# Optimization experiments

Hardware: AMD Instinct MI355X
Metric: run time of the kernel (lower is better)

The kernel has to match this reference:

```python
import functools
import jax
import jax.numpy as jnp
from jax import lax

D_MODEL = 1024
BATCH = 4
SEQ = 8192
DEPTH = 1
DEC_BATCH = 128
DEC_SEQ = 8
PAST_LEN = 16384
PAGE_SIZE = 128

MLA_HEADS = 8
MLA_NOPE = 64
ROPE_DIM = 32
MLA_V = 64
Q_RANK = 256
KV_RANK = 128
RW_HEADS = 8
RW_HEAD_DIM = 64
RW_DIM = RW_HEADS * RW_HEAD_DIM
D_WLORA = 64
D_ALORA = 64
D_GLORA = 128
RW_COLS = 3 * RW_DIM + D_WLORA + D_ALORA + D_GLORA
D_MIX = MLA_HEADS * MLA_V + RW_DIM
IN_COLS = Q_RANK + KV_RANK + ROPE_DIM + RW_COLS
D_FF = 2816
ROPE_BASE = 10000.0
Q_BLOCK = 128
SM_SCALE = (MLA_NOPE + ROPE_DIM) ** -0.5
ALPHA = (2 * DEPTH) ** 0.25
BETA = (8 * DEPTH) ** -0.25
NEG = -1e30
LN_EPS = 1e-5
RMS_EPS = 1e-6
GN_EPS = 64e-5


def _layernorm(x, g, b):
    xf = x.astype(jnp.float32)
    mu = jnp.mean(xf, -1, keepdims=True)
    var = jnp.mean(jnp.square(xf - mu), -1, keepdims=True)
    return ((xf - mu) * lax.rsqrt(var + LN_EPS) * g + b).astype(x.dtype)


def _rmsnorm(x, g):
    xf = x.astype(jnp.float32)
    return (xf * lax.rsqrt(jnp.mean(jnp.square(xf), -1, keepdims=True) + RMS_EPS) * g).astype(x.dtype)


def _swiglu(x, w_gate, w_up, w_down):
    return (jax.nn.silu(x @ w_gate) * (x @ w_up)) @ w_down


def _rope_tables(pos):
    inv = ROPE_BASE ** (-jnp.arange(0, ROPE_DIM, 2, dtype=jnp.float32) / ROPE_DIM)
    ang = pos[:, None] * inv[None, :]
    return jnp.cos(ang), jnp.sin(ang)


def _rope(x, cos, sin):
    xf = x.astype(jnp.float32)
    x1, x2 = jnp.split(xf, 2, axis=-1)
    return jnp.concatenate([x1 * cos - x2 * sin, x1 * sin + x2 * cos], axis=-1).astype(x.dtype)


def _mla_scores(q_lat, q_rope, ckv, krope):
    return (jnp.einsum('bqhr,bkr->bhqk', q_lat, ckv)
            + jnp.einsum('bqhp,bkp->bhqk', q_rope, krope)) * SM_SCALE


def _prompt_attend(q_lat, q_rope, ckv, krope):
    B, S, H, R = q_lat.shape
    qb = min(Q_BLOCK, S)
    nb = S // qb
    ckv_f = ckv.astype(jnp.float32)
    kr_f = krope.astype(jnp.float32)
    ql = q_lat.astype(jnp.float32).reshape(B, nb, qb, H, R).transpose(1, 0, 2, 3, 4)
    qr = q_rope.astype(jnp.float32).reshape(B, nb, qb, H, ROPE_DIM).transpose(1, 0, 2, 3, 4)
    kpos = jnp.arange(S)

    def block(args):
        i, q_i, qr_i = args
        qpos = i * qb + jnp.arange(qb)
        s = _mla_scores(q_i, qr_i, ckv_f, kr_f)
        s = jnp.where((qpos[:, None] >= kpos[None, :])[None, None], s, NEG)
        p = jax.nn.softmax(s, axis=-1)
        return jnp.einsum('bhqk,bkr->bqhr', p, ckv_f)

    o = lax.map(block, (jnp.arange(nb), ql, qr))
    return o.transpose(1, 0, 2, 3, 4).reshape(B, S, H, R).astype(q_lat.dtype)


def _online_update(carry, s, vals):
    m, l, acc = carry
    m_new = jnp.maximum(m, jnp.max(s, axis=-1))
    corr = jnp.exp(m - m_new)
    p = jnp.exp(s - m_new[..., None])
    l = l * corr + jnp.sum(p, axis=-1)
    acc = acc * corr[..., None] + jnp.einsum('bhqk,bkr->bhqr', p, vals)
    return (m_new, l, acc)


def _sample_attend(q_lat, q_rope, ckv_new, kr_new, cache_ckv, cache_krope, page_table):
    B, Q, H, R = q_lat.shape
    qf = q_lat.astype(jnp.float32)
    qr = q_rope.astype(jnp.float32)
    init = (jnp.full((B, H, Q), NEG, jnp.float32), jnp.zeros((B, H, Q), jnp.float32),
            jnp.zeros((B, H, Q, R), jnp.float32))

    def body(carry, pages):
        ckv_b = cache_ckv[pages].astype(jnp.float32)
        kr_b = cache_krope[pages].astype(jnp.float32)
        return _online_update(carry, _mla_scores(qf, qr, ckv_b, kr_b), ckv_b), None

    carry, _ = lax.scan(body, init, page_table.T)
    cn = ckv_new.astype(jnp.float32)
    s = _mla_scores(qf, qr, cn, kr_new.astype(jnp.float32))
    s = jnp.where(jnp.tril(jnp.ones((Q, Q), bool))[None, None], s, NEG)
    m, l, acc = _online_update(carry, s, cn)
    return (acc / l[..., None]).transpose(0, 2, 1, 3).astype(q_lat.dtype)


def _rwkv7_recurrence(state0, r, decay, k, v, a, b):
    def step(S, inp):
        r_t, w_t, k_t, v_t, a_t, b_t = inp
        sa = jnp.einsum('bhvk,bhk->bhv', S, a_t)
        S = S * w_t[:, :, None, :] + sa[..., None] * b_t[:, :, None, :] + v_t[..., None] * k_t[:, :, None, :]
        return S, jnp.einsum('bhvk,bhk->bhv', S, r_t)

    xs = tuple(jnp.moveaxis(t, 1, 0) for t in (r, decay, k, v, a, b))
    S, ys = lax.scan(step, state0, xs)
    return S, jnp.moveaxis(ys, 0, 1)


def _token_mixer(x, pos, shift_buf, wkv0, attend, w_in, q_norm_g, w_uq, kv_norm_g, w_uk, w_uv,
                 shift_mu, w0, w_lora_up, a0, a_lora_up, g_lora_up, k_k, k_a, r_k, lnx_g, lnx_b, w_out):
    B, S, _ = x.shape
    proj = x @ w_in
    c_q, c_kv, k_rope, rw = jnp.split(proj, [Q_RANK, Q_RANK + KV_RANK, Q_RANK + KV_RANK + ROPE_DIM], axis=-1)
    q = jnp.einsum('bsc,chd->bshd', _rmsnorm(c_q, q_norm_g), w_uq)
    q_nope, q_rope = q[..., :MLA_NOPE], q[..., MLA_NOPE:]
    ckv = _rmsnorm(c_kv, kv_norm_g)
    cos, sin = _rope_tables(pos)
    q_rope = _rope(q_rope, cos[:, None], sin[:, None])
    k_rope = _rope(k_rope, cos, sin)
    q_lat = jnp.einsum('bshn,rhn->bshr', q_nope, w_uk)
    o_lat = attend(q_lat, q_rope, ckv, k_rope)
    y_mla = jnp.einsum('bshr,rhv->bshv', o_lat, w_uv).reshape(B, S, MLA_HEADS * MLA_V)
    prev = jnp.concatenate([shift_buf[:, None].astype(rw.dtype), rw[:, :-1]], axis=1)
    rws = (rw + (prev - rw) * shift_mu).astype(jnp.float32)
    r, k, v, dw, da, dg = jnp.split(rws, [RW_DIM, 2 * RW_DIM, 3 * RW_DIM, 3 * RW_DIM + D_WLORA,
                                          3 * RW_DIM + D_WLORA + D_ALORA], axis=-1)
    w = -jax.nn.softplus(-(w0 + jnp.tanh(dw) @ w_lora_up)) - 0.5
    decay = jnp.exp(-jnp.exp(w))
    a = jax.nn.sigmoid(a0 + da @ a_lora_up)
    g = jax.nn.sigmoid(dg) @ g_lora_up

    def heads(t):
        return t.reshape(B, S, RW_HEADS, RW_HEAD_DIM)

    kk = heads(k * k_k)
    kk = kk / jnp.maximum(jnp.sqrt(jnp.sum(jnp.square(kk), -1, keepdims=True)), 1e-12)
    k = k * (1.0 + (a - 1.0) * k_a)
    r_h, k_h, v_h, a_h = heads(r), heads(k), heads(v), heads(a)
    wkv, o = _rwkv7_recurrence(wkv0.astype(jnp.float32), r_h, heads(decay), k_h, v_h, -kk, kk * a_h)
    mu = jnp.mean(o, -1, keepdims=True)
    var = jnp.mean(jnp.square(o - mu), -1, keepdims=True)
    o = (o - mu) * lax.rsqrt(var + GN_EPS) * lnx_g.reshape(RW_HEADS, RW_HEAD_DIM) + lnx_b.reshape(RW_HEADS, RW_HEAD_DIM)
    o = o + jnp.sum(r_h * k_h * r_k, axis=-1, keepdims=True) * v_h
    y_rw = (o.reshape(B, S, RW_DIM) * g).astype(x.dtype)
    y = jnp.concatenate([y_mla, y_rw], axis=-1) @ w_out
    return y, ckv, k_rope, wkv, rw[:, -1]


def _layer(x, pos, shift_buf, wkv0, attend, lp, mp):
    x = _layernorm(ALPHA * x + 0.5 * _swiglu(x, lp['ffa_w_gate'], lp['ffa_w_up'], lp['ffa_w_down']),
                   lp['ln1_g'], lp['ln1_b'])
    m, ckv, kr, wkv, buf = _token_mixer(x, pos, shift_buf, wkv0, attend, **mp)
    x = _layernorm(ALPHA * x + m, lp['ln2_g'], lp['ln2_b'])
    x = _layernorm(ALPHA * x + 0.5 * _swiglu(x, lp['ffb_w_gate'], lp['ffb_w_up'], lp['ffb_w_down']),
                   lp['ln3_g'], lp['ln3_b'])
    return x, ckv, kr, wkv, buf


def setup_inputs(seed: int = 0) -> dict:
    key = jax.random.key(seed)
    ks = iter(jax.random.split(key, 48))
    f32 = jnp.float32

    def nrm(shape, scale):
        return jax.random.normal(next(ks), shape, f32) * scale

    def gain(shape):
        return 1.0 + nrm(shape, 0.05)

    def bias(shape):
        return nrm(shape, 0.02)

    L = DEPTH
    n_pages = PAST_LEN // PAGE_SIZE
    n_used = DEC_BATCH * n_pages
    n_phys = n_used + n_used // 4
    page_table = jax.random.permutation(next(ks), n_phys)[:n_used].reshape(DEC_BATCH, n_pages).astype(jnp.int32)
    return {
        'x_prompt': nrm((BATCH, SEQ, D_MODEL), 1.0),
        'x_sample': nrm((DEC_BATCH, DEC_SEQ, D_MODEL), 1.0),
        'cache_ckv': nrm((L, n_phys, PAGE_SIZE, KV_RANK), 1.0),
        'cache_krope': nrm((L, n_phys, PAGE_SIZE, ROPE_DIM), 1.0),
        'state_wkv': nrm((L, DEC_BATCH, RW_HEADS, RW_HEAD_DIM, RW_HEAD_DIM), 0.3),
        'state_shift': nrm((L, DEC_BATCH, RW_COLS), 1.0),
        'page_table': page_table,
        'ln1_g': gain((L, D_MODEL)),
        'ln1_b': bias((L, D_MODEL)),
        'ffa_w_gate': nrm((L, D_MODEL, D_FF), D_MODEL ** -0.5),
        'ffa_w_up': nrm((L, D_MODEL, D_FF), D_MODEL ** -0.5),
        'ffa_w_down': nrm((L, D_FF, D_MODEL), BETA * D_FF ** -0.5),
        'w_in': nrm((L, D_MODEL, IN_COLS), D_MODEL ** -0.5),
        'q_norm_g': gain((L, Q_RANK)),
        'w_uq': nrm((L, Q_RANK, MLA_HEADS, MLA_NOPE + ROPE_DIM), Q_RANK ** -0.5),
        'kv_norm_g': gain((L, KV_RANK)),
        'w_uk': nrm((L, KV_RANK, MLA_HEADS, MLA_NOPE), KV_RANK ** -0.5),
        'w_uv': nrm((L, KV_RANK, MLA_HEADS, MLA_V), KV_RANK ** -0.5),
        'shift_mu': jax.random.uniform(next(ks), (L, RW_COLS), f32),
        'w0': -1.0 + nrm((L, RW_DIM), 0.5),
        'w_lora_up': nrm((L, D_WLORA, RW_DIM), D_WLORA ** -0.5),
        'a0': nrm((L, RW_DIM), 0.1),
        'a_lora_up': nrm((L, D_ALORA, RW_DIM), D_ALORA ** -0.5),
        'g_lora_up': nrm((L, D_GLORA, RW_DIM), D_GLORA ** -0.5),
        'k_k': 0.85 + nrm((L, RW_DIM), 0.05),
        'k_a': 1.0 + nrm((L, RW_DIM), 0.05),
        'r_k': nrm((L, RW_HEADS, RW_HEAD_DIM), 0.1),
        'lnx_g': gain((L, RW_DIM)),
        'lnx_b': bias((L, RW_DIM)),
        'w_out': nrm((L, D_MIX, D_MODEL), BETA * D_MIX ** -0.5),
        'ln2_g': gain((L, D_MODEL)),
        'ln2_b': bias((L, D_MODEL)),
        'ffb_w_gate': nrm((L, D_MODEL, D_FF), D_MODEL ** -0.5),
        'ffb_w_up': nrm((L, D_MODEL, D_FF), D_MODEL ** -0.5),
        'ffb_w_down': nrm((L, D_FF, D_MODEL), BETA * D_FF ** -0.5),
        'ln3_g': gain((L, D_MODEL)),
        'ln3_b': bias((L, D_MODEL)),
# ... rest of the reference not shown
```

## Files before the change

### kernel.hip

```cpp
#include <hip/hip_runtime.h>
#include <cstdio>
#include <cstdint>
namespace pg8 {
#define PG8_LAS __attribute__((address_space(3)))
typedef unsigned short bf16_t;
typedef short bf16x8 __attribute__((ext_vector_type(8)));
typedef float f32x4 __attribute__((ext_vector_type(4)));
typedef unsigned u32x4 __attribute__((ext_vector_type(4)));
constexpr int BM = 256, BK = 64, HALF = 128, HTB = HALF * BK * 2  , STAGE_BYTES = 8 * HTB, NXCD = 8, WGM = 8;

__host__ __device__ __forceinline__ int lds_byte(int r, int c) { const int st = (r >> 4) * 2 + (c >> 5), rr = r & 15, cc = c & 31, ob = rr * 64 + cc * 2; return st * 1024 + (ob ^ (((ob >> 9) & 1) << 5)); }
__host__ __device__ __forceinline__ void stage_rc(int b, int& R, int& C) { const int st = b / 1024, sb = b % 1024, swz = sb ^ (((sb >> 9) & 1) << 5); R = (st >> 1) * 16 + swz / 64; C = (st & 1) * 32 + (swz % 64) / 2; }
__host__ __device__ __forceinline__ int perm32(int rho) { const int n = rho >> 4, i = rho & 15; return 8 * (i >> 2) + 4 * n + (i & 3); }

struct Unit { int pm, pn, pk; };
struct Gemm { const bf16_t* A; const bf16_t* Bt; int M, N, K, ld; };

struct StaticOrder {
    int nM, nN, nwg, G, c;
    __host__ __device__ void init(int M, int N, int G_, int c_) { nM = M / BM; nN = N / BM; nwg = nM * nN; G = G_; c = c_; }
    __host__ __device__ bool next(int i, Unit& u) const {
        const long L = (long)i * G + c; if (L >= nwg) return false;
        int wgid = (int)L; { const int q = nwg / NXCD, r = nwg % NXCD, xcd = wgid % NXCD, off = wgid / NXCD; wgid = (xcd < r ? xcd * (q + 1) : r * (q + 1) + (xcd - r) * q) + off; }
        const int nig = WGM * nN, gid = wgid / nig, fm = gid * WGM, gsz = (nM - fm) < WGM ? (nM - fm) : WGM;
// ... 36 lines not shown
struct EpiResid {
    static constexpr bool PERM = false, AFTER_DRAIN = false;
    const float* base0; const float* base1; int split; float* Z; int ldc; float alpha, sc;
    __device__ __forceinline__ void operator()(const f32x4 (&acc)[2][2][4][2], const Unit& u, int wr, int wc, int fr, int fq) const {
        const int row0 = u.pm * BM + wr * 64 + fr, col0 = u.pn * BM + wc * 32 + 4 * fq;
        const float* bp = (u.pm * BM < split) ? base0 : base1 - (size_t)split * ldc;
#pragma unroll
        for (int ai = 0; ai < 2; ++ai)
#pragma unroll
            for (int m = 0; m < 4; ++m) {
                const size_t off = (size_t)(row0 + ai * HALF + m * 16) * ldc + col0;
#pragma unroll
                for (int bj = 0; bj < 2; ++bj)
#pragma unroll
                    for (int n = 0; n < 2; ++n) { const size_t o = off + bj * HALF + n * 16; const f32x4 b = *(const f32x4*)(bp + o); *(f32x4*)(Z + o) = b * alpha + acc[ai][bj][m][n] * sc; }
            }
    }
};
struct EpiF32 {
    static constexpr bool PERM = false, AFTER_DRAIN = false;
    float* O; int ldc;
    __device__ __forceinline__ void operator()(const f32x4 (&acc)[2][2][4][2], const Unit& u, int wr, int wc, int fr, int fq) const {
        const int row0 = u.pm * BM + wr * 64 + fr, col0 = u.pn * BM + wc * 32 + 4 * fq;
#pragma unroll
        for (int ai = 0; ai < 2; ++ai)
#pragma unroll
            for (int m = 0; m < 4; ++m) {
                const size_t off = (size_t)(row0 + ai * HALF + m * 16) * ldc + col0;
#pragma unroll
                for (int bj = 0; bj < 2; ++bj)
// ... 51 lines not shown
                        bf16_t* p = Q + (size_t)row * 1280 + (4 * bj + wc) * 160 + 128 + 8 * fq;
                        const f32x4 v0 = acc[ai][bj][m][0], v1 = acc[ai][bj][m][1];
                        u32x4 w;
                        w.x = cvt_pk_bf16((v0[0] * c[0] - v0[1] * s[0]) * qscale, (v0[0] * s[0] + v0[1] * c[0]) * qscale);
                        w.y = cvt_pk_bf16((v0[2] * c[1] - v0[3] * s[1]) * qscale, (v0[2] * s[1] + v0[3] * c[1]) * qscale);
                        w.z = cvt_pk_bf16((v1[0] * c[2] - v1[1] * s[2]) * qscale, (v1[0] * s[2] + v1[1] * c[2]) * qscale);
                        w.w = cvt_pk_bf16((v1[2] * c[3] - v1[3] * s[3]) * qscale, (v1[2] * s[3] + v1[3] * c[3]) * qscale);
                        *(u32x4*)p = w;
                    }
                }
        }
    }
};
template <class Epi, class Sched, bool ALIGN_EPI = false, bool SP2 = false>
__device__ __forceinline__ void gemm_phase(PG8_LAS unsigned char* lds, const Gemm g, const Sched& S, const Epi& E) {
    const int tid = threadIdx.x, wid = __builtin_amdgcn_readfirstlane(tid >> 6), lane = tid & 63, wr = wid >> 2, wc = wid & 3, fr = lane & 15, fq = lane >> 4;
    const int K = g.K, LD = g.ld ? g.ld : g.K, nt = K / BK;
    unsigned voffA[2], voffB[2];
#pragma unroll
    for (int i = 0; i < 2; ++i) { int R, C; stage_rc(tid * 16 + i * 8192, R, C); const int Rb = Epi::PERM ? ((R & ~31) + perm32(R & 31)) : R;
        voffA[i] = (unsigned)(R * LD + C) * 2u; voffB[i] = (unsigned)(Rb * LD + C) * 2u; }
    const size_t kstep = (size_t)(BK * 2);
    const size_t hstep = (size_t)HALF * LD * 2;
    const size_t tstep = 2 * hstep;
    const unsigned ldsw = (unsigned)wid * 1024u;
    const int aoff = lds_byte(wr * 64 + fr, fq * 8), boff = lds_byte(wc * 32 + fr, fq * 8);
#define PG8_SA(b, h) (((b) * 2 + (h)) * HTB)
#define PG8_SB(b, h) ((4 + (b) * 2 + (h)) * HTB)
#define PG8_STAGE(bufoff, gbase, voff) do { _Pragma("unroll") for (int _i = 0; _i < 2; ++_i) \
        __builtin_amdgcn_global_load_lds((const unsigned*)((const char*)(gbase) + (voff)[_i]), (PG8_LAS unsigned*)(lds + (bufoff) + ldsw + _i * 8192), 16, 0, 0); } while (0)
#define PG8_LDA(dst, b, h) do { _Pragma("unroll") for (int m = 0; m < 4; ++m) _Pragma("unroll") for (int k = 0; k < 2; ++k) dst[m][k] = *(const PG8_LAS bf16x8*)(lds + PG8_SA(b, h) + aoff + m * 2048 + k * 1024); } while (0)
// ... 273 lines not shown
              for (int j = 0; j < 64; ++j) s += a[j] * b[(size_t)j * 1024]; v = s; }
          else v = wo[(size_t)(512 + k - 1024) * 1024 + n];
          WO[(size_t)n * 1536 + k] = (bf16)f2bf(v); } }
    { float* ct = (float*)(ws + WS_ROPE); float* st = ct + ROPE_N * 16;
      for (int i = gt; i < ROPE_N * 16; i += NGT) { const int tix = i >> 4, f = i & 15; const double pos = (double)(tix < 8192 ? tix : 16384 + (tix - 8192));
          double inv = 1.0; for (int q = 0; q < f; ++q) inv *= 0.5623413251903491;
          const double ang = pos * inv; const double kq = __builtin_rint(ang * 0.15915494309189535); const double r = __builtin_fma(-kq, 6.283185307179586, ang) - kq * 2.4492935982947064e-16;
          double s, c; sincos_d(r, s, c); ct[i] = (float)c; st[i] = (float)s; } }
    { bf16* XNB = (bf16*)(ws + WS_XNB);
      for (int m = gw; m < M; m += NGW) { const float* xr = m < MP ? P.in[0] + (size_t)m * DM : P.in[1] + (size_t)(m - MP) * DM;
          const GAS f32x4* x4 = (const GAS f32x4*)xr + lane; GAS v2u* o = (GAS v2u*)(XNB + (size_t)m * DM) + lane;
#pragma unroll
          for (int j = 0; j < 4; ++j) { const f32x4 v = x4[64 * j]; o[64 * j] = (v2u){pk2(v.x, v.y), pk2(v.z, v.w)}; } } }
}

DI void ln_phase(const float* Z, const float* g, const float* b, float* Xf, bf16* Xb, const float* part, int nk, const float* sbase, float alpha, float sc, int gw, int NGW, int lane) {
    f32x4 gv[4], bv[4];
#pragma unroll
    for (int j = 0; j < 4; ++j) { gv[j] = ((const GAS f32x4*)g)[lane + 64 * j]; bv[j] = ((const GAS f32x4*)b)[lane + 64 * j]; }
    for (int m = gw; m < M; m += NGW) {
        f32x4 v[4]; float s = 0.f;
        if (m < MP) {
            const GAS f32x4* zr = (const GAS f32x4*)(Z + (size_t)m * DM) + lane;
#pragma unroll
            for (int j = 0; j < 4; ++j) v[j] = zr[64 * j];
        } else {
            const GAS f32x4* br = (const GAS f32x4*)(sbase + (size_t)(m - MP) * DM) + lane; f32x4 a[4];
#pragma unroll
            for (int j = 0; j < 4; ++j) { v[j] = br[64 * j] * alpha; a[j] = (f32x4){0.f, 0.f, 0.f, 0.f}; }
            for (int k = 0; k < nk; ++k) { const GAS f32x4* pr = (const GAS f32x4*)(part + ((size_t)k * MS + (m - MP)) * DM) + lane;
#pragma unroll
                for (int j = 0; j < 4; ++j) a[j] += pr[64 * j]; }
#pragma unroll
            for (int j = 0; j < 4; ++j) v[j] += a[j] * sc;
        }
#pragma unroll
        for (int j = 0; j < 4; ++j) s += (v[j].x + v[j].y) + (v[j].z + v[j].w);
        const float mean = wave_sum(s) * (1.f / DM); float s2 = 0.f;
#pragma unroll
        for (int j = 0; j < 4; ++j) { v[j] = v[j] - mean; s2 += (v[j].x * v[j].x + v[j].y * v[j].y) + (v[j].z * v[j].z + v[j].w * v[j].w); }
        const float rstd = 1.f / sqrtf(wave_sum(s2) * (1.f / DM) + LN_EPS);
#pragma unroll
        for (int j = 0; j < 4; ++j) { v[j] = v[j] * rstd * gv[j] + bv[j]; }
        if (Xf) { GAS f32x4* o = (GAS f32x4*)(Xf + (size_t)m * DM) + lane;
// ... 242 lines not shown
constexpr int CBUF = 16384, CNBUF = 5, C_YOFF = CNBUF * CBUF, C_YBUF = 16 * 64 * 4;
static_assert(C_YOFF + 2 * C_YBUF <= RING_BYTES, "chunked scan LDS map");
DI void cscan_item(LAS unsigned char* lds, const unsigned char* OPS, const float* G15, const float* PROJ, const float* mu, float* Y, float* fin, int chain, int tid, int wave, int lane) {
    const int bb = chain >> 3, hd = chain & 7, i = lane & 15, q = lane >> 4, rowbase = 16 * (wave & 3);
    const bool comp = wave < 4;
    const size_t m0 = (size_t)bb * SEQ, task0 = (size_t)chain * NCHUNK;
    const char* sp[2]; unsigned sstr[2];
#pragma unroll
    for (int k2 = 0; k2 < 2; ++k2) { int slot = wave + 8 * k2; if (slot == 15) slot = 0;
        if (slot < 10) { sp[k2] = (const char*)(OPS + (task0 * 10 + slot) * 1024 + lane * 16); sstr[k2] = OPS_TASK; }
        else if (slot == 10) { sp[k2] = (const char*)(G15 + task0 * 64) + (lane & 15) * 16; sstr[k2] = 256; }
        else { sp[k2] = (const char*)(PROJ + (m0 + 4 * (slot - 11) + (lane >> 4)) * INP + (INC - RWC) + 1024 + hd * 64) + (lane & 15) * 16; sstr[k2] = 16 * INP * 4; } }
    const float muv = ((const GAS float*)mu)[1024 + hd * 64 + rowbase + i];
#define CS_DMA(c) do { const int cn_ = min((c), NCHUNK - 1); LAS unsigned char* db_ = lds + ((c) % CNBUF) * CBUF + wave * 1024; _Pragma("unroll") for (int k2 = 0; k2 < 2; ++k2) \
        __builtin_amdgcn_global_load_lds((const GAS unsigned*)(sp[k2] + (size_t)cn_ * sstr[k2]), (LAS unsigned*)(db_ + k2 * 8192), 16, 0, 0); } while (0)
#define CS_FLUSH(cc) do { const int t_ = (tid - 256) >> 4, c4_ = (tid - 256) & 15; \
        *(GAS f4*)(Y + (m0 + (size_t)(cc) * 16 + t_) * RWD + hd * 64 + 4 * c4_) = *(const LAS f4*)(lds + C_YOFF + ((cc) & 1) * C_YBUF + (t_ * 64 + 4 * c4_) * 4); } while (0)
    CS_DMA(0); CS_DMA(1); CS_DMA(2);
    asm volatile("s_waitcnt vmcnt(4) lgkmcnt(0)" ::: "memory"); __builtin_amdgcn_s_barrier(); asm volatile("" ::: "memory");
    f4 sacc[4];
#pragma unroll
    for (int dt = 0; dt < 4; ++dt) sacc[dt] = (f4){0.f, 0.f, 0.f, 0.f};
    for (int c = 0; c < NCHUNK; ++c) {
        CS_DMA(c + 3);
        if (comp) {
            const LAS unsigned char* buf = lds + (c % CNBUF) * CBUF;
            const LAS unsigned char* fb = buf + lane * 16;
            bf16x8 sb0, sb1;
            { v4u w; w.x = cvtpk(sacc[0].x, sacc[0].y); w.y = cvtpk(sacc[0].z, sacc[0].w); w.z = cvtpk(sacc[1].x, sacc[1].y); w.w = cvtpk(sacc[1].z, sacc[1].w); sb0 = __builtin_bit_cast(bf16x8, w);
              w.x = cvtpk(sacc[2].x, sacc[2].y); w.y = cvtpk(sacc[2].z, sacc[2].w); w.z = cvtpk(sacc[3].x, sacc[3].y); w.w = cvtpk(sacc[3].z, sacc[3].w); sb1 = __builtin_bit_cast(bf16x8, w); }
            const LAS float* vp = (const LAS float*)(buf + 11 * 1024) + (4 * q) * 64 + rowbase + i;
            float vm1 = 0.f;
            if (q != 0) vm1 = vp[-64]; else if (c != 0) vm1 = ((const LAS float*)(lds + ((c + CNBUF - 1) % CNBUF) * CBUF + 11 * 1024))[15 * 64 + rowbase + i];
            const float x0 = vp[0], x1 = vp[64], x2 = vp[128], x3 = vp[192];
            const float v0 = x0 + (vm1 - x0) * muv, v1 = x1 + (x0 - x1) * muv, v2 = x2 + (x1 - x2) * muv, v3 = x3 + (x2 - x3) * muv;
            const unsigned vlo = cvtpk(v0, v1), vhi = cvtpk(v2, v3);
            const bf16x8 uv0 = __builtin_bit_cast(bf16x8, (v4u){0u, 0u, vlo, vhi});
            f4 u = {0.f, 0.f, 0.f, 0.f};
            u = CS_MFMA(*(const LAS bf16x8*)(fb), sb0, u); u = CS_MFMA(*(const LAS bf16x8*)(fb + 1024), sb1, u); u = CS_MFMA(*(const LAS bf16x8*)(fb + 2048), uv0, u);
            const bf16x8 uv = __builtin_bit_cast(bf16x8, (v4u){cvtpk(u.x, u.y), cvtpk(u.z, u.w), vlo, vhi});
            f4 y = {0.f, 0.f, 0.f, 0.f};
            y = CS_MFMA(*(const LAS bf16x8*)(fb + 3072), sb0, y); y = CS_MFMA(*(const LAS bf16x8*)(fb + 4096), sb1, y); y = CS_MFMA(*(const LAS bf16x8*)(fb + 5120), uv, y);
            LAS float* yb = (LAS float*)(lds + C_YOFF + (c & 1) * C_YBUF) + (4 * q) * 64 + rowbase + i;
            yb[0] = y.x; yb[64] = y.y; yb[128] = y.z; yb[192] = y.w;
#pragma unroll
            for (int dt = 0; dt < 4; ++dt) { const f4 gg = *(const LAS f4*)(buf + 10 * 1024 + (16 * dt + 4 * q) * 4); sacc[dt] = CS_MFMA(*(const LAS bf16x8*)(fb + (6 + dt) * 1024), uv, sacc[dt] * gg); }
            asm volatile("s_waitcnt vmcnt(4) lgkmcnt(0)" ::: "memory");
        } else {
            if (c >= 1) CS_FLUSH(c - 1);
            if (c == 0) asm volatile("s_waitcnt vmcnt(4) lgkmcnt(0)" ::: "memory"); else if (c == 1) asm volatile("s_waitcnt vmcnt(5) lgkmcnt(0)" ::: "memory"); else asm volatile("s_waitcnt vmcnt(6) lgkmcnt(0)" ::: "memory");
        }
        __builtin_amdgcn_s_barrier(); asm volatile("" ::: "memory");
    }
    if (!comp) CS_FLUSH(NCHUNK - 1);
    else {
        float* fo = fin + (size_t)chain * 4096 + (size_t)(rowbase + i) * 64 + 4 * q;
#pragma unroll
        for (int dt = 0; dt < 4; ++dt) *(GAS f4*)(fo + 16 * dt) = sacc[dt];
    }
#undef CS_DMA
#undef CS_FLUSH
    asm volatile("s_waitcnt vmcnt(0) lgkmcnt(0)" ::: "memory"); __builtin_amdgcn_s_barrier(); asm volatile("" ::: "memory");
}
}
namespace att {
constexpr int KSTEP_B = 1152, SUB_BYTES = 10 * KSTEP_B;
DI unsigned img_off(unsigned row, unsigned ch) { return (unsigned)KSTEP_B * (ch >> 1) + 32u * row + 16u * ((ch & 1u) ^ ((row >> 3) & 1u)); }
// ... 266 lines not shown
            }
        }
        if (isA || c == 0) asm volatile("s_waitcnt vmcnt(3) lgkmcnt(0)" ::: "memory"); else if (c == 1) asm volatile("s_waitcnt vmcnt(4) lgkmcnt(0)" ::: "memory"); else asm volatile("s_waitcnt vmcnt(5) lgkmcnt(0)" ::: "memory");
        __builtin_amdgcn_s_barrier(); asm volatile("" ::: "memory");
    }
    if (!isA) { const int cc = nchunk - 1, t_ = tid - 256, st = t_ >> 4, r16 = t_ & 15;
        if (st < min(SCAN_CHUNK, T - cc * SCAN_CHUNK))
            Y[(size_t)(m0 + cc * SCAN_CHUNK + st) * RWD + hd * 64 + quarter * 16 + r16] = *(const LAS float*)(lds + SCAN_YOFF + (cc & 1) * SCAN_YBUF + (st * 16 + r16) * 4); }
#undef SCAN_DMA
#undef SCAN_WAIT_BAR
#undef SCAN_OP
    if (isA) *(GAS f32x4*)(fin + (size_t)row * 64 + 4 * j) = s;
    asm volatile("s_waitcnt vmcnt(0) lgkmcnt(0)" ::: "memory"); __builtin_amdgcn_s_barrier(); asm volatile("" ::: "memory");
}

constexpr int Q_PSCAN = 32, Q_SATT = 256, Q_PATT = 1024, Q_SSCAN = 4096, Q_TOTAL = Q_PSCAN + Q_SATT + Q_PATT + Q_SSCAN;
template <int MODE, int VAR> DI void mixer_phase(const Ptrs& P, LAS unsigned char* lds, volatile LAS unsigned* MISC, gu32* ctl, int tid, int wave, int lane) {
    unsigned char* ws = P.ws;
    const bf16* QB = (const bf16*)(ws + WS_QB); const bf16* CKVB = (const bf16*)(ws + WS_CKVB); const bf16* KRB = (const bf16*)(ws + WS_KRB); bf16* OM = (bf16*)(ws + WS_OM);
    const float* SC5 = (const float*)(ws + WS_SC5); const float* RKV = (const float*)(ws + WS_RKV); const float* SCAL = (const float*)(ws + WS_SCAL); float* Y = (float*)(ws + WS_Y);
#define Q_POP() do { if (tid == 0) MISC[0] = __hip_atomic_fetch_add(ctl + CW_QHEAD, 1u, RLX_AGENT); __syncthreads(); it = (int)MISC[0]; __syncthreads(); it = __builtin_amdgcn_readfirstlane(it); } while (0)
    int it; Q_POP();
#ifndef MK_SKIP_PSCAN
    if (MODE == 0 || MODE == 1)
    while (it < Q_PSCAN) {
        if (VAR == 0) cs::cscan_item(lds, ws + WS_OPS, (const float*)(ws + WS_G15), (const float*)(ws + WS_PROJ), P.in[18], Y, P.out + O_WKVP, it, tid, wave, lane);
        else cs::cscan_item(lds, ws + WS_OPS, (const float*)(ws + WS_G15), (const float*)(ws + WS_PROJ), P.in[18], (float*)(ws + WS_END), (float*)(ws + WS_END + 80 * MiB), it, tid, wave, lane);
        Q_POP(); }
#endif
    if (MODE == 2 || MODE == 3) { while (it < Q_PSCAN) Q_POP(); }
    if (MODE == 3) { while (it < Q_PSCAN + Q_SATT) Q_POP(); }
#ifndef MK_SKIP_SATT
    if (MODE == 0 || MODE == 2)
    while (it < Q_PSCAN + Q_SATT) {
        const int u = it - Q_PSCAN; att::sample_unit(lds, QB, CKVB, KRB, P.in[2], P.in[3], (const int*)P.in[6], (float*)(ws + WS_PO), (float*)(ws + WS_PML), u >> 1, u & 1, tid, wave, lane);
        Q_POP(); }
#endif
#ifndef MK_SKIP_PATT
    if (MODE == 0 || MODE == 3)
    while (it < Q_PSCAN + Q_SATT + Q_PATT) {
        const int u = it - Q_PSCAN - Q_SATT; att::prompt_unit(lds, QB, CKVB, KRB, OM, u & 3, 255 - (u >> 2), tid, wave, lane);
        Q_POP(); }
#endif
#ifndef MK_SKIP_SSCAN
    if (MODE == 0)
    while (it < Q_TOTAL) {
        const int u = it - Q_PSCAN - Q_SATT - Q_PATT, ch = u >> 2, qtr = u & 3, b = ch >> 3, hd = ch & 7;
        scan_item<0>(lds, SC5, RKV, SCAL, Y, P.in[4] + (size_t)ch * 4096, P.out + O_WKVS + (size_t)ch * 4096, MP + b * DS, DS, hd, qtr, tid, wave, lane);
        Q_POP(); }
#endif
#undef Q_POP
}
constexpr int N_PHASES = 15;
#ifndef MK_REP_MIX
#define MK_REP_MIX 1
#endif
#ifndef MK_DUP_PH
#define MK_DUP_PH -1
#endif
#define DUP_PH(k, ...) do { if (MK_DUP_PH == (k)) { xcd_barrier(bar); __VA_ARGS__ } } while (0)
#ifndef MK_DUP_VAR
#define MK_DUP_VAR 0
#endif
#ifndef MK_DUP_MODE
#define MK_DUP_MODE 0
// ... 21 lines not shown
    gu32* ctl = (gu32*)(ws + WS_CTL);
    for (int u = tid; u < (LDS_BYTES - LDSCTL_OFF) / 4; u += NWAVES * 64) ((LAS unsigned*)(lds + LDSCTL_OFF))[u] = 0u;
    __syncthreads();
    const int lo = args.ph_lo, hi = args.ph_hi;
    const bool one_launch = (hi - lo) > 1;
    XcdBarrier bar; bar.bar = (unsigned*)(ctl + CW_BAR); bar.x = 0; bar.st = nullptr;
    if (one_launch) bar = xcd_barrier_post((unsigned*)(ctl + CW_BAR), MISC + 8);
#ifndef MK_ONLY
#define MK_ONLY -1
#endif
#define IN(k) ((MK_ONLY < 0 || (k) == MK_ONLY) && lo <= (k) && (k) < hi)
#define SEAM(k) do { if (IN(k) && IN((k) + 1)) xcd_barrier(bar); } while (0)
    bf16* XNB = (bf16*)(ws + WS_XNB); bf16* HB = (bf16*)(ws + WS_HB); float* Z = (float*)(ws + WS_Z); float* X1 = (float*)(ws + WS_X1); float* X2 = (float*)(ws + WS_X2);
    const float* cosT = (const float*)(ws + WS_ROPE); const float* sinT = cosT + ROPE_N * 16;

    if (IN(0)) { p0_prologue(P, lds, gw, NGW, wave, lane); SEAM(0); }
#define PH1_BODY do {    \
        pg8::Gemm g{XNB, (const bf16*)(ws + WS_WGUA), M, 2 * FF, DM}; pg8::StaticOrder S; S.init(M, 2 * FF, G, bx); \
        pg8::EpiSwiGLU E{HB, FF}; \
        pg8::gemm_phase<pg8::EpiSwiGLU, pg8::StaticOrder, true, true>(lds + RING_OFF, g, S, E); } while (0)
    if (IN(1)) { PH1_BODY; DUP_PH(1, PH1_BODY;); DUP_SEL(MK_REP_GEMM)(PH1_BODY;) SEAM(1); }
#define SPLIT_BODY(Aop, Wop, KFULL) do { int k256 = 256; asm volatile("" : "+s"(k256)); \
        pg8::Gemm g{Aop, Wop, M, DM, k256, KFULL}; pg8::SplitOrder S; S.init(MS / 256, DM / 256, (KFULL) / 256, MP / 256, G, bx); \
        pg8::EpiPart E{(float*)(ws + WS_PART), DM, MP, (size_t)MS * DM}; \
        pg8::gemm_phase<pg8::EpiPart, pg8::SplitOrder, true, true>(lds + RING_OFF, g, S, E); } while (0)
#define PH2_BODY do {    \
        { pg8::Gemm g{HB, (const bf16*)(ws + WS_WDA), MP, DM, FF, 0}; pg8::StaticOrder S; S.init(MP, DM, G, bx); \
          pg8::EpiResid E{P.in[0], P.in[0], MP, Z, DM, ALPHA, 0.5f}; \
          pg8::gemm_phase<pg8::EpiResid, pg8::StaticOrder, true, true>(lds + RING_OFF, g, S, E); } \
        SPLIT_BODY(HB, (const bf16*)(ws + WS_WDA), FF); } while (0)
    if (IN(2)) { PH2_BODY; DUP_PH(2, PH2_BODY;); DUP_SEL(MK_REP_GEMM)(PH2_BODY;) SEAM(2); }
#define PH3_BODY do { ln_phase(Z, P.in[7], P.in[8], X1, XNB, (const float*)(ws + WS_PART), FF / 256, P.in[1], ALPHA, 0.5f, gw, NGW, lane); } while (0)
    if (IN(3)) { PH3_BODY; DUP_PH(3, PH3_BODY;); DUP_SEL(MK_REP_EW)(PH3_BODY;) SEAM(3); }
#define PH4_BODY do {    \
        pg8::Gemm g{XNB, (const bf16*)(ws + WS_WIN), M, INP, DM}; pg8::StaticOrder S; S.init(M, INP, G, bx); \
        pg8::EpiF32 E{(float*)(ws + WS_PROJ), INP}; \
        pg8::gemm_phase<pg8::EpiF32, pg8::StaticOrder, true, true>(lds + RING_OFF, g, S, E); } while (0)
    if (IN(4)) { PH4_BODY; DUP_PH(4, PH4_BODY;); DUP_SEL(MK_REP_GEMM)(PH4_BODY;) SEAM(4); }
#define PH5_BODY do { prep_a(P, gw, NGW, lane); } while (0)
    if (IN(5)) { PH5_BODY; DUP_PH(5, PH5_BODY;); DUP_SEL(MK_REP_EW)(PH5_BODY;) SEAM(5); }
#define PH6_BODY do {    \
        int k256 = 256; asm volatile("" : "+s"(k256));           \
        { pg8::Gemm g{(const bf16*)(ws + WS_CQN), (const bf16*)(ws + WS_WQ), M, 1280, k256}; pg8::StaticOrder S; S.init(M, 1280, G, bx); \
          pg8::EpiQ E{(bf16*)(ws + WS_QB), cosT, sinT, QSCALE}; \
          pg8::gemm_phase<pg8::EpiQ, pg8::StaticOrder, true, true>(lds + RING_OFF, g, S, E); } \
        { pg8::Gemm g{(const bf16*)(ws + WS_LA), (const bf16*)(ws + WS_WL), M, 1536, k256}; pg8::StaticOrder S; S.init(M, 1536, G, bx); \
          pg8::EpiF32 E{(float*)(ws + WS_LO), 1536}; \
          pg8::gemm_phase<pg8::EpiF32, pg8::StaticOrder, true, true>(lds + RING_OFF, g, S, E); } \
        } while (0)
    if (IN(6)) { PH6_BODY; DUP_PH(6, PH6_BODY;); DUP_SEL(MK_REP_GEMM)(PH6_BODY;) SEAM(6); }
#define PH7_BODY do { prep_c(P, gw, NGW, lane); cs::chunk_prep((const float*)(ws + WS_PROJ), P.in[18], (const float*)(ws + WS_LO), P.in[19], P.in[21], P.in[24], P.in[25], P.in[26], (float*)(ws + WS_SCAL), ws + WS_OPS, (float*)(ws + WS_G15), lds, gw, NGW, wave, lane); } while (0)
    if (IN(7)) { PH7_BODY; DUP_PH(7, PH7_BODY;); DUP_SEL(MK_REP_EW)(PH7_BODY;) SEAM(7); }
    if (IN(8)) { mixer_phase<0, 0>(P, lds, MISC, ctl, tid, wave, lane); DUP_SEL(MK_REP_MIX)(mixer_phase<MK_DUP_MODE, MK_DUP_VAR>(P, lds, MISC, ctl + 64, tid, wave, lane);) SEAM(8); }
#define PH9_BODY do { post_phase(P, gw, NGW, lane); } while (0)
    if (IN(9)) { PH9_BODY; DUP_PH(9, PH9_BODY;); DUP_SEL(MK_REP_EW)(PH9_BODY;) SEAM(9); }
#define PH10_BODY do {   \
        { pg8::Gemm g{(const bf16*)(ws + WS_OM), (const bf16*)(ws + WS_WO), MP, DM, 1536, 0}; pg8::StaticOrder S; S.init(MP, DM, G, bx); \
          pg8::EpiResid E{X1, X1, M, Z, DM, ALPHA, 1.0f}; \
          pg8::gemm_phase<pg8::EpiResid, pg8::StaticOrder, true, true>(lds + RING_OFF, g, S, E); } \
        SPLIT_BODY((const bf16*)(ws + WS_OM), (const bf16*)(ws + WS_WO), 1536); } while (0)
    if (IN(10)) { PH10_BODY; DUP_PH(10, PH10_BODY;); DUP_SEL(MK_REP_GEMM)(PH10_BODY;) SEAM(10); }
#define PH11_BODY do { ln_phase(Z, P.in[30], P.in[31], X2, XNB, (const float*)(ws + WS_PART), 1536 / 256, X1 + (size_t)MP * DM, ALPHA, 1.0f, gw, NGW, lane); } while (0)
    if (IN(11)) { PH11_BODY; DUP_PH(11, PH11_BODY;); DUP_SEL(MK_REP_EW)(PH11_BODY;) SEAM(11); }
#define PH12_BODY do {   \
        pg8::Gemm g{XNB, (const bf16*)(ws + WS_WGUB), M, 2 * FF, DM}; pg8::StaticOrder S; S.init(M, 2 * FF, G, bx); \
        pg8::EpiSwiGLU E{HB, FF}; \
        pg8::gemm_phase<pg8::EpiSwiGLU, pg8::StaticOrder, true, true>(lds + RING_OFF, g, S, E); } while (0)
    if (IN(12)) { PH12_BODY; DUP_PH(12, PH12_BODY;); DUP_SEL(MK_REP_GEMM)(PH12_BODY;) SEAM(12); }
#define PH13_BODY do {   \
        { pg8::Gemm g{HB, (const bf16*)(ws + WS_WDB), MP, DM, FF, 0}; pg8::StaticOrder S; S.init(MP, DM, G, bx); \
          pg8::EpiResid E{X2, X2, M, Z, DM, ALPHA, 0.5f}; \
          pg8::gemm_phase<pg8::EpiResid, pg8::StaticOrder, true, true>(lds + RING_OFF, g, S, E); } \
        SPLIT_BODY(HB, (const bf16*)(ws + WS_WDB), FF); } while (0)
    if (IN(13)) { PH13_BODY; DUP_PH(13, PH13_BODY;); DUP_SEL(MK_REP_GEMM)(PH13_BODY;) SEAM(13); }
#define PH14_BODY do { ln_phase(Z, P.in[35], P.in[36], P.out + O_YP, nullptr, (const float*)(ws + WS_PART), FF / 256, X2 + (size_t)MP * DM, ALPHA, 0.5f, gw, NGW, lane); } while (0)
    if (IN(14)) { PH14_BODY; DUP_PH(14, PH14_BODY;); DUP_SEL(MK_REP_EW)(PH14_BODY;) }
#undef IN
#undef SEAM
#undef P
}

#ifndef MK_PER_PHASE
#define MK_PER_PHASE 0
#endif
extern "C" void kernel_launch(void* const* d_in, const int* in_sizes, int n_in, void* d_out, int out_size, void* d_ws, size_t ws_size, hipStream_t stream) {
    static int grid = 0;
    if (grid == 0) {
        if (n_in != 37 || (size_t)out_size != O_END || ws_size < WS_END) { fprintf(stderr, "kernel_launch: unexpected shapes: n_in %d out %d ws %zu\n", n_in, out_size, ws_size); grid = -1; return; }
        int dev = 0, cus = 0, per_cu = 0;
        if (hipGetDevice(&dev) != hipSuccess || hipDeviceGetAttribute(&cus, hipDeviceAttributeMultiprocessorCount, dev) != hipSuccess) { grid = -1; return; }
// ... 20 lines not shown
```

Baseline: 3.066 ms.

## Read residuals from bf16 normed buffer, reorder mixer queues, unroll chunk-scan buffers

The residual epilogues and LayerNorm phases now read the residual base from the bf16 normalized buffer XNB instead of separate fp32 X1/X2 copies, and the fp32 X1/X2 writes are dropped. This halves residual read traffic and removes the fp32 stores, but the residual is now rounded to bf16 before the alpha scaling. The mixer phase gets a separate work queue for sample attention: a quarter of blocks drain it first, and the rest pick it up after the other work. The chunk-scan loop is unrolled over the buffer ring so buffer indices become compile-time constants, and a thread-id opaque asm hint is added in the GEMM.

```diff
diff --git a/kernel.hip b/kernel.hip
--- a/kernel.hip
+++ b/kernel.hip
@@ -74,6 +74,26 @@
                 for (int bj = 0; bj < 2; ++bj)
 #pragma unroll
                     for (int n = 0; n < 2; ++n) { const size_t o = off + bj * HALF + n * 16; const f32x4 b = *(const f32x4*)(bp + o); *(f32x4*)(Z + o) = b * alpha + acc[ai][bj][m][n] * sc; }
+            }
+    }
+};
+struct EpiResidB {
+    static constexpr bool PERM = false, AFTER_DRAIN = false;
+    const bf16_t* base; float* Z; int ldc; float alpha, sc;
+    __device__ __forceinline__ void operator()(const f32x4 (&acc)[2][2][4][2], const Unit& u, int wr, int wc, int fr, int fq) const {
+        typedef unsigned u32x2 __attribute__((ext_vector_type(2)));
+        const int row0 = u.pm * BM + wr * 64 + fr, col0 = u.pn * BM + wc * 32 + 4 * fq;
+#pragma unroll
+        for (int ai = 0; ai < 2; ++ai)
+#pragma unroll
+            for (int m = 0; m < 4; ++m) {
+                const size_t off = (size_t)(row0 + ai * HALF + m * 16) * ldc + col0;
+#pragma unroll
+                for (int bj = 0; bj < 2; ++bj)
+#pragma unroll
+                    for (int n = 0; n < 2; ++n) { const size_t o = off + bj * HALF + n * 16; const u32x2 w = *(const u32x2*)(base + o);
+                        const f32x4 b = {__builtin_bit_cast(float, w.x << 16), __builtin_bit_cast(float, w.x & 0xffff0000u), __builtin_bit_cast(float, w.y << 16), __builtin_bit_cast(float, w.y & 0xffff0000u)};
+                        *(f32x4*)(Z + o) = b * alpha + acc[ai][bj][m][n] * sc; }
             }
     }
 };
@@ -155,7 +175,8 @@
 };
 template <class Epi, class Sched, bool ALIGN_EPI = false, bool SP2 = false>
 __device__ __forceinline__ void gemm_phase(PG8_LAS unsigned char* lds, const Gemm g, const Sched& S, const Epi& E) {
-    const int tid = threadIdx.x, wid = __builtin_amdgcn_readfirstlane(tid >> 6), lane = tid & 63, wr = wid >> 2, wc = wid & 3, fr = lane & 15, fq = lane >> 4;
+    int tid_ = threadIdx.x; asm volatile("" : "+v"(tid_));
+    const int tid = tid_, wid = __builtin_amdgcn_readfirstlane(tid >> 6), lane = tid & 63, wr = wid >> 2, wc = wid & 3, fr = lane & 15, fq = lane >> 4;
     const int K = g.K, LD = g.ld ? g.ld : g.K, nt = K / BK;
     unsigned voffA[2], voffB[2];
 #pragma unroll
@@ -459,7 +480,7 @@
           for (int j = 0; j < 4; ++j) { const f32x4 v = x4[64 * j]; o[64 * j] = (v2u){pk2(v.x, v.y), pk2(v.z, v.w)}; } } }
 }
 
-DI void ln_phase(const float* Z, const float* g, const float* b, float* Xf, bf16* Xb, const float* part, int nk, const float* sbase, float alpha, float sc, int gw, int NGW, int lane) {
+DI void ln_phase(const float* Z, const float* g, const float* b, float* Xf, bf16* Xb, const float* part, int nk, const float* sbase, const bf16* sbaseb, float alpha, float sc, int gw, int NGW, int lane) {
     f32x4 gv[4], bv[4];
 #pragma unroll
     for (int j = 0; j < 4; ++j) { gv[j] = ((const GAS f32x4*)g)[lane + 64 * j]; bv[j] = ((const GAS f32x4*)b)[lane + 64 * j]; }
@@ -470,9 +491,15 @@
 #pragma unroll
             for (int j = 0; j < 4; ++j) v[j] = zr[64 * j];
         } else {
-            const GAS f32x4* br = (const GAS f32x4*)(sbase + (size_t)(m - MP) * DM) + lane; f32x4 a[4];
-#pragma unroll
-            for (int j = 0; j < 4; ++j) { v[j] = br[64 * j] * alpha; a[j] = (f32x4){0.f, 0.f, 0.f, 0.f}; }
+            f32x4 a[4];
+            if (sbaseb) { const GAS v2u* bb = (const GAS v2u*)(sbaseb + (size_t)(m - MP) * DM) + lane;
+#pragma unroll
+                for (int j = 0; j < 4; ++j) { const v2u w = bb[64 * j]; v[j] = (f32x4){__builtin_bit_cast(float, w.x << 16), __builtin_bit_cast(float, w.x & 0xffff0000u), __builtin_bit_cast(float, w.y << 16), __builtin_bit_cast(float, w.y & 0xffff0000u)} * alpha; }
+            } else { const GAS f32x4* br = (const GAS f32x4*)(sbase + (size_t)(m - MP) * DM) + lane;
+#pragma unroll
+                for (int j = 0; j < 4; ++j) v[j] = br[64 * j] * alpha; }
+#pragma unroll
+            for (int j = 0; j < 4; ++j) a[j] = (f32x4){0.f, 0.f, 0.f, 0.f};
             for (int k = 0; k < nk; ++k) { const GAS f32x4* pr = (const GAS f32x4*)(part + ((size_t)k * MS + (m - MP)) * DM) + lane;
 #pragma unroll
                 for (int j = 0; j < 4; ++j) a[j] += pr[64 * j]; }
@@ -745,6 +772,8 @@
     const float muv = ((const GAS float*)mu)[1024 + hd * 64 + rowbase + i];
 #define CS_DMA(c) do { const int cn_ = min((c), NCHUNK - 1); LAS unsigned char* db_ = lds + ((c) % CNBUF) * CBUF + wave * 1024; _Pragma("unroll") for (int k2 = 0; k2 < 2; ++k2) \
         __builtin_amdgcn_global_load_lds((const GAS unsigned*)(sp[k2] + (size_t)cn_ * sstr[k2]), (LAS unsigned*)(db_ + k2 * 8192), 16, 0, 0); } while (0)
+#define CS_DMAK(c, kbuf) do { const int cn_ = min((c), NCHUNK - 1); LAS unsigned char* db_ = lds + (kbuf) * CBUF + wave * 1024; _Pragma("unroll") for (int k2 = 0; k2 < 2; ++k2) \
+        __builtin_amdgcn_global_load_lds((const GAS unsigned*)(sp[k2] + (size_t)cn_ * sstr[k2]), (LAS unsigned*)(db_ + k2 * 8192), 16, 0, 0); } while (0)
 #define CS_FLUSH(cc) do { const int t_ = (tid - 256) >> 4, c4_ = (tid - 256) & 15; \
         *(GAS f4*)(Y + (m0 + (size_t)(cc) * 16 + t_) * RWD + hd * 64 + 4 * c4_) = *(const LAS f4*)(lds + C_YOFF + ((cc) & 1) * C_YBUF + (t_ * 64 + 4 * c4_) * 4); } while (0)
     CS_DMA(0); CS_DMA(1); CS_DMA(2);
@@ -752,17 +781,20 @@
     f4 sacc[4];
 #pragma unroll
     for (int dt = 0; dt < 4; ++dt) sacc[dt] = (f4){0.f, 0.f, 0.f, 0.f};
-    for (int c = 0; c < NCHUNK; ++c) {
-        CS_DMA(c + 3);
+    for (int c0 = 0; c0 < NCHUNK; c0 += CNBUF) {
+#pragma unroll
+      for (int kb5 = 0; kb5 < CNBUF; ++kb5) {
+        const int c = c0 + kb5; if (c >= NCHUNK) break;
+        CS_DMAK(c + 3, (kb5 + 3) % CNBUF);
         if (comp) {
-            const LAS unsigned char* buf = lds + (c % CNBUF) * CBUF;
+            const LAS unsigned char* buf = lds + kb5 * CBUF;
             const LAS unsigned char* fb = buf + lane * 16;
             bf16x8 sb0, sb1;
             { v4u w; w.x = cvtpk(sacc[0].x, sacc[0].y); w.y = cvtpk(sacc[0].z, sacc[0].w); w.z = cvtpk(sacc[1].x, sacc[1].y); w.w = cvtpk(sacc[1].z, sacc[1].w); sb0 = __builtin_bit_cast(bf16x8, w);
               w.x = cvtpk(sacc[2].x, sacc[2].y); w.y = cvtpk(sacc[2].z, sacc[2].w); w.z = cvtpk(sacc[3].x, sacc[3].y); w.w = cvtpk(sacc[3].z, sacc[3].w); sb1 = __builtin_bit_cast(bf16x8, w); }
             const LAS float* vp = (const LAS float*)(buf + 11 * 1024) + (4 * q) * 64 + rowbase + i;
             float vm1 = 0.f;
-            if (q != 0) vm1 = vp[-64]; else if (c != 0) vm1 = ((const LAS float*)(lds + ((c + CNBUF - 1) % CNBUF) * CBUF + 11 * 1024))[15 * 64 + rowbase + i];
+            if (q != 0) vm1 = vp[-64]; else if (c != 0) vm1 = ((const LAS float*)(lds + ((kb5 + CNBUF - 1) % CNBUF) * CBUF + 11 * 1024))[15 * 64 + rowbase + i];
             const float x0 = vp[0], x1 = vp[64], x2 = vp[128], x3 = vp[192];
             const float v0 = x0 + (vm1 - x0) * muv, v1 = x1 + (x0 - x1) * muv, v2 = x2 + (x1 - x2) * muv, v3 = x3 + (x2 - x3) * muv;
             const unsigned vlo = cvtpk(v0, v1), vhi = cvtpk(v2, v3);
@@ -782,6 +814,7 @@
             if (c == 0) asm volatile("s_waitcnt vmcnt(4) lgkmcnt(0)" ::: "memory"); else if (c == 1) asm volatile("s_waitcnt vmcnt(5) lgkmcnt(0)" ::: "memory"); else asm volatile("s_waitcnt vmcnt(6) lgkmcnt(0)" ::: "memory");
         }
         __builtin_amdgcn_s_barrier(); asm volatile("" ::: "memory");
+      }
     }
     if (!comp) CS_FLUSH(NCHUNK - 1);
     else {
@@ -1078,41 +1111,41 @@
     asm volatile("s_waitcnt vmcnt(0) lgkmcnt(0)" ::: "memory"); __builtin_amdgcn_s_barrier(); asm volatile("" ::: "memory");
 }
 
-constexpr int Q_PSCAN = 32, Q_SATT = 256, Q_PATT = 1024, Q_SSCAN = 4096, Q_TOTAL = Q_PSCAN + Q_SATT + Q_PATT + Q_SSCAN;
+constexpr int Q_PSCAN = 32, Q_SATT = 256, Q_PATT = 1024, Q_SSCAN = 4096, Q_PTOTAL = Q_PSCAN + Q_PATT + Q_SSCAN;
 template <int MODE, int VAR> DI void mixer_phase(const Ptrs& P, LAS unsigned char* lds, volatile LAS unsigned* MISC, gu32* ctl, int tid, int wave, int lane) {
     unsigned char* ws = P.ws;
     const bf16* QB = (const bf16*)(ws + WS_QB); const bf16* CKVB = (const bf16*)(ws + WS_CKVB); const bf16* KRB = (const bf16*)(ws + WS_KRB); bf16* OM = (bf16*)(ws + WS_OM);
     const float* SC5 = (const float*)(ws + WS_SC5); const float* RKV = (const float*)(ws + WS_RKV); const float* SCAL = (const float*)(ws + WS_SCAL); float* Y = (float*)(ws + WS_Y);
-#define Q_POP() do { if (tid == 0) MISC[0] = __hip_atomic_fetch_add(ctl + CW_QHEAD, 1u, RLX_AGENT); __syncthreads(); it = (int)MISC[0]; __syncthreads(); it = __builtin_amdgcn_readfirstlane(it); } while (0)
-    int it; Q_POP();
-#ifndef MK_SKIP_PSCAN
+#define Q_POP(var, word) do { if (tid == 0) MISC[0] = __hip_atomic_fetch_add(ctl + CW_QHEAD + (word), 1u, RLX_AGENT); __syncthreads(); var = (int)MISC[0]; __syncthreads(); var = __builtin_amdgcn_readfirstlane(var); } while (0)
+    int is_ = Q_SATT, it;
+    if ((MODE == 0) && (blockIdx.x & 3) == 0) {
+        Q_POP(is_, 16);
+        while (is_ < Q_SATT) {
+            att::sample_unit(lds, QB, CKVB, KRB, P.in[2], P.in[3], (const int*)P.in[6], (float*)(ws + WS_PO), (float*)(ws + WS_PML), is_ >> 1, is_ & 1, tid, wave, lane);
+            Q_POP(is_, 16); }
+    }
+    Q_POP(it, 0);
     if (MODE == 0 || MODE == 1)
     while (it < Q_PSCAN) {
         if (VAR == 0) cs::cscan_item(lds, ws + WS_OPS, (const float*)(ws + WS_G15), (const float*)(ws + WS_PROJ), P.in[18], Y, P.out + O_WKVP, it, tid, wave, lane);
         else cs::cscan_item(lds, ws + WS_OPS, (const float*)(ws + WS_G15), (const float*)(ws + WS_PROJ), P.in[18], (float*)(ws + WS_END), (float*)(ws + WS_END + 80 * MiB), it, tid, wave, lane);
-        Q_POP(); }
-#endif
-    if (MODE == 2 || MODE == 3) { while (it < Q_PSCAN) Q_POP(); }
-    if (MODE == 3) { while (it < Q_PSCAN + Q_SATT) Q_POP(); }
-#ifndef MK_SKIP_SATT
-    if (MODE == 0 || MODE == 2)
-    while (it < Q_PSCAN + Q_SATT) {
-        const int u = it - Q_PSCAN; att::sample_unit(lds, QB, CKVB, KRB, P.in[2], P.in[3], (const int*)P.in[6], (float*)(ws + WS_PO), (float*)(ws + WS_PML), u >> 1, u & 1, tid, wave, lane);
-        Q_POP(); }
-#endif
-#ifndef MK_SKIP_PATT
+        Q_POP(it, 0); }
+    if (MODE == 3) { while (it < Q_PSCAN) Q_POP(it, 0); }
     if (MODE == 0 || MODE == 3)
-    while (it < Q_PSCAN + Q_SATT + Q_PATT) {
-        const int u = it - Q_PSCAN - Q_SATT; att::prompt_unit(lds, QB, CKVB, KRB, OM, u & 3, 255 - (u >> 2), tid, wave, lane);
-        Q_POP(); }
-#endif
-#ifndef MK_SKIP_SSCAN
+    while (it < Q_PSCAN + Q_PATT) {
+        const int u = it - Q_PSCAN; att::prompt_unit(lds, QB, CKVB, KRB, OM, u & 3, 255 - (u >> 2), tid, wave, lane);
+        Q_POP(it, 0); }
     if (MODE == 0)
-    while (it < Q_TOTAL) {
-        const int u = it - Q_PSCAN - Q_SATT - Q_PATT, ch = u >> 2, qtr = u & 3, b = ch >> 3, hd = ch & 7;
+    while (it < Q_PTOTAL) {
+        const int u = it - Q_PSCAN - Q_PATT, ch = u >> 2, qtr = u & 3, b = ch >> 3, hd = ch & 7;
         scan_item<0>(lds, SC5, RKV, SCAL, Y, P.in[4] + (size_t)ch * 4096, P.out + O_WKVS + (size_t)ch * 4096, MP + b * DS, DS, hd, qtr, tid, wave, lane);
-        Q_POP(); }
-#endif
+        Q_POP(it, 0); }
+    if (MODE == 0 || MODE == 2) {
+        Q_POP(is_, 16);
+        while (is_ < Q_SATT) {
+            att::sample_unit(lds, QB, CKVB, KRB, P.in[2], P.in[3], (const int*)P.in[6], (float*)(ws + WS_PO), (float*)(ws + WS_PML), is_ >> 1, is_ & 1, tid, wave, lane);
+            Q_POP(is_, 16); }
+    }
 #undef Q_POP
 }
 constexpr int N_PHASES = 15;
@@ -1164,7 +1197,7 @@
     bf16* XNB = (bf16*)(ws + WS_XNB); bf16* HB = (bf16*)(ws + WS_HB); float* Z = (float*)(ws + WS_Z); float* X1 = (float*)(ws + WS_X1); float* X2 = (float*)(ws + WS_X2);
     const float* cosT = (const float*)(ws + WS_ROPE); const float* sinT = cosT + ROPE_N * 16;
 
-    if (IN(0)) { p0_prologue(P, lds, gw, NGW, wave, lane); SEAM(0); }
+    if (IN(0)) { p0_prologue(P, lds, gw, NGW, wave, lane); DUP_PH(0, p0_prologue(P, lds, gw, NGW, wave, lane);); SEAM(0); }
 #define PH1_BODY do {    \
         pg8::Gemm g{XNB, (const bf16*)(ws + WS_WGUA), M, 2 * FF, DM}; pg8::StaticOrder S; S.init(M, 2 * FF, G, bx); \
         pg8::EpiSwiGLU E{HB, FF}; \
@@ -1180,7 +1213,7 @@
           pg8::gemm_phase<pg8::EpiResid, pg8::StaticOrder, true, true>(lds + RING_OFF, g, S, E); } \
         SPLIT_BODY(HB, (const bf16*)(ws + WS_WDA), FF); } while (0)
     if (IN(2)) { PH2_BODY; DUP_PH(2, PH2_BODY;); DUP_SEL(MK_REP_GEMM)(PH2_BODY;) SEAM(2); }
-#define PH3_BODY do { ln_phase(Z, P.in[7], P.in[8], X1, XNB, (const float*)(ws + WS_PART), FF / 256, P.in[1], ALPHA, 0.5f, gw, NGW, lane); } while (0)
+#define PH3_BODY do { ln_phase(Z, P.in[7], P.in[8], nullptr, XNB, (const float*)(ws + WS_PART), FF / 256, P.in[1], nullptr, ALPHA, 0.5f, gw, NGW, lane); } while (0)
     if (IN(3)) { PH3_BODY; DUP_PH(3, PH3_BODY;); DUP_SEL(MK_REP_EW)(PH3_BODY;) SEAM(3); }
 #define PH4_BODY do {    \
         pg8::Gemm g{XNB, (const bf16*)(ws + WS_WIN), M, INP, DM}; pg8::StaticOrder S; S.init(M, INP, G, bx); \
@@ -1201,16 +1234,16 @@
     if (IN(6)) { PH6_BODY; DUP_PH(6, PH6_BODY;); DUP_SEL(MK_REP_GEMM)(PH6_BODY;) SEAM(6); }
 #define PH7_BODY do { prep_c(P, gw, NGW, lane); cs::chunk_prep((const float*)(ws + WS_PROJ), P.in[18], (const float*)(ws + WS_LO), P.in[19], P.in[21], P.in[24], P.in[25], P.in[26], (float*)(ws + WS_SCAL), ws + WS_OPS, (float*)(ws + WS_G15), lds, gw, NGW, wave, lane); } while (0)
     if (IN(7)) { PH7_BODY; DUP_PH(7, PH7_BODY;); DUP_SEL(MK_REP_EW)(PH7_BODY;) SEAM(7); }
-    if (IN(8)) { mixer_phase<0, 0>(P, lds, MISC, ctl, tid, wave, lane); DUP_SEL(MK_REP_MIX)(mixer_phase<MK_DUP_MODE, MK_DUP_VAR>(P, lds, MISC, ctl + 64, tid, wave, lane);) SEAM(8); }
+    if (IN(8)) { mixer_phase<0, 0>(P, lds, MISC, ctl, tid, wave, lane); DUP_SEL(MK_REP_MIX)(mixer_phase<MK_DUP_MODE, MK_DUP_VAR>(P, lds, MISC, ctl + 128, tid, wave, lane);) SEAM(8); }
 #define PH9_BODY do { post_phase(P, gw, NGW, lane); } while (0)
     if (IN(9)) { PH9_BODY; DUP_PH(9, PH9_BODY;); DUP_SEL(MK_REP_EW)(PH9_BODY;) SEAM(9); }
 #define PH10_BODY do {   \
         { pg8::Gemm g{(const bf16*)(ws + WS_OM), (const bf16*)(ws + WS_WO), MP, DM, 1536, 0}; pg8::StaticOrder S; S.init(MP, DM, G, bx); \
-          pg8::EpiResid E{X1, X1, M, Z, DM, ALPHA, 1.0f}; \
-          pg8::gemm_phase<pg8::EpiResid, pg8::StaticOrder, true, true>(lds + RING_OFF, g, S, E); } \
+          pg8::EpiResidB E{XNB, Z, DM, ALPHA, 1.0f}; \
+          pg8::gemm_phase<pg8::EpiResidB, pg8::StaticOrder, true, true>(lds + RING_OFF, g, S, E); } \
         SPLIT_BODY((const bf16*)(ws + WS_OM), (const bf16*)(ws + WS_WO), 1536); } while (0)
     if (IN(10)) { PH10_BODY; DUP_PH(10, PH10_BODY;); DUP_SEL(MK_REP_GEMM)(PH10_BODY;) SEAM(10); }
-#define PH11_BODY do { ln_phase(Z, P.in[30], P.in[31], X2, XNB, (const float*)(ws + WS_PART), 1536 / 256, X1 + (size_t)MP * DM, ALPHA, 1.0f, gw, NGW, lane); } while (0)
+#define PH11_BODY do { ln_phase(Z, P.in[30], P.in[31], nullptr, XNB, (const float*)(ws + WS_PART), 1536 / 256, nullptr, XNB + (size_t)MP * DM, ALPHA, 1.0f, gw, NGW, lane); } while (0)
     if (IN(11)) { PH11_BODY; DUP_PH(11, PH11_BODY;); DUP_SEL(MK_REP_EW)(PH11_BODY;) SEAM(11); }
 #define PH12_BODY do {   \
         pg8::Gemm g{XNB, (const bf16*)(ws + WS_WGUB), M, 2 * FF, DM}; pg8::StaticOrder S; S.init(M, 2 * FF, G, bx); \
@@ -1219,11 +1252,11 @@
     if (IN(12)) { PH12_BODY; DUP_PH(12, PH12_BODY;); DUP_SEL(MK_REP_GEMM)(PH12_BODY;) SEAM(12); }
 #define PH13_BODY do {   \
         { pg8::Gemm g{HB, (const bf16*)(ws + WS_WDB), MP, DM, FF, 0}; pg8::StaticOrder S; S.init(MP, DM, G, bx); \
-          pg8::EpiResid E{X2, X2, M, Z, DM, ALPHA, 0.5f}; \
-          pg8::gemm_phase<pg8::EpiResid, pg8::StaticOrder, true, true>(lds + RING_OFF, g, S, E); } \
+          pg8::EpiResidB E{XNB, Z, DM, ALPHA, 0.5f}; \
+          pg8::gemm_phase<pg8::EpiResidB, pg8::StaticOrder, true, true>(lds + RING_OFF, g, S, E); } \
         SPLIT_BODY(HB, (const bf16*)(ws + WS_WDB), FF); } while (0)
     if (IN(13)) { PH13_BODY; DUP_PH(13, PH13_BODY;); DUP_SEL(MK_REP_GEMM)(PH13_BODY;) SEAM(13); }
-#define PH14_BODY do { ln_phase(Z, P.in[35], P.in[36], P.out + O_YP, nullptr, (const float*)(ws + WS_PART), FF / 256, X2 + (size_t)MP * DM, ALPHA, 0.5f, gw, NGW, lane); } while (0)
+#define PH14_BODY do { ln_phase(Z, P.in[35], P.in[36], P.out + O_YP, nullptr, (const float*)(ws + WS_PART), FF / 256, nullptr, XNB + (size_t)MP * DM, ALPHA, 0.5f, gw, NGW, lane); } while (0)
     if (IN(14)) { PH14_BODY; DUP_PH(14, PH14_BODY;); DUP_SEL(MK_REP_EW)(PH14_BODY;) }
 #undef IN
 #undef SEAM
```

Measured after the change: 2.899 ms. 1.06x faster.
